# Optimization experiments

Hardware: AMD Instinct MI355X
Metric: run time of the kernel (lower is better)

The kernel has to match this reference:

```python
"""Hybrid bidirectional encoder trunk (DEPTH layers) applied to two request batches that share one set of weights.

Each layer: h = RMSNorm(x). A single combined input projection of h is partitioned into
  mixer A: 2-D neighbourhood attention on the (ROWS, GRID_W) token grid with a learned per-head 2-D relative position bias,
  mixer B: differential attention (two softmax maps, learned lambda, head-wise RMSNorm) with bidirectional ALiBi,
  mixer C: LongNet dilated sliding-window attention, three (window, dilation) head groups combined by softmax denominators, ALiBi,
  one SiLU gate path per mixer (width of that mixer's output) and three per-channel merge gates.
Branch output * SiLU(gate path) is projected to D_MODEL, branches are merged with sigmoid gates, one output projection, residual add.
Final RMSNorm.

Inputs : x_prompt (BATCH, SEQ, D_MODEL), x_sample (DEC_BATCH, DEC_SEQ, D_MODEL), per-layer weights stacked on a leading DEPTH axis.
Outputs: (y_prompt (BATCH, SEQ, D_MODEL), y_sample (DEC_BATCH, DEC_SEQ, D_MODEL)).
"""
import math
import jax, jax.numpy as jnp
from jax import lax
import numpy as np

D_MODEL = 1024
BATCH = 16
SEQ = 2048
DEPTH = 4
DEC_BATCH = 8
DEC_SEQ = 4096

GRID_W = 64
HEAD_DIM = 64
RMS_EPS = 1e-6
NEG_INF = -1e30

NA_HEADS = 8
NA_WIN_ROWS = 8
NA_WIN_COLS = 16
NA_COL_BLOCK = 16
NA_KEY_COLS = NA_COL_BLOCK + NA_WIN_COLS

DIFF_HEADS = 4
DIFF_Q_BLOCK = 128

DIL_PAIRS = ((128, 1), (512, 4), (2048, 16))
DIL_GROUPS = 3
DIL_HEADS = 4
DIL_Q_BLOCK = 64

A_W = NA_HEADS * HEAD_DIM
B_QK = DIFF_HEADS * 2 * HEAD_DIM
B_W = DIFF_HEADS * 2 * HEAD_DIM
C_QKV = DIL_GROUPS * DIL_HEADS * HEAD_DIM
C_W = DIL_HEADS * HEAD_DIM
N_BRANCH = 3
IN_SPLITS = (A_W, A_W, A_W, A_W, B_QK, B_QK, B_W, B_W, C_QKV, C_QKV, C_QKV, C_W, N_BRANCH * D_MODEL)
IN_WIDTH = 4 * A_W + 2 * B_QK + 2 * B_W + 3 * C_QKV + C_W + N_BRANCH * D_MODEL


def rms_norm(x, g):
    xf = x.astype(jnp.float32)
    y = xf * lax.rsqrt(jnp.mean(xf * xf, axis=-1, keepdims=True) + RMS_EPS)
    return (y * g.astype(jnp.float32)).astype(x.dtype)


def alibi_slopes(n):
    return jnp.asarray(2.0 ** (-8.0 * np.arange(1, n + 1) / n), dtype=jnp.float32)


def neighborhood_attention(q, k, v, rpb):
    b, l, h, dh = q.shape
    rows = l // GRID_W
    kh = min(NA_WIN_ROWS, rows)
    n_cb = GRID_W // NA_COL_BLOCK
    qcol = np.arange(GRID_W).reshape(n_cb, NA_COL_BLOCK)
    qstart = np.clip(qcol - NA_WIN_COLS // 2, 0, GRID_W - NA_WIN_COLS)
    kstart = np.clip(np.arange(n_cb) * NA_COL_BLOCK - NA_WIN_COLS // 2, 0, GRID_W - NA_KEY_COLS)
    kcol = kstart[:, None] + np.arange(NA_KEY_COLS)
    col_ok = (kcol[:, None, :] >= qstart[:, :, None]) & (kcol[:, None, :] < qstart[:, :, None] + NA_WIN_COLS)
    col_idx = np.clip(kcol[:, None, :] - qcol[:, :, None] + NA_WIN_COLS - 1, 0, 2 * NA_WIN_COLS - 2)
    mask = jnp.asarray(np.broadcast_to(col_ok[:, None, :, None, :], (n_cb, 1, NA_COL_BLOCK, kh, NA_KEY_COLS)).reshape(n_cb, 1, NA_COL_BLOCK, kh * NA_KEY_COLS))
    row_start = np.clip(np.arange(rows) - kh // 2, 0, rows - kh).astype(np.int32)
    qg = (q * dh ** -0.5).reshape(b, rows, n_cb, NA_COL_BLOCK, h, dh)
    kg = k.reshape(b, rows, GRID_W, h, dh)
    vg = v.reshape(b, rows, GRID_W, h, dh)
    rpb32 = rpb.astype(jnp.float32)

    def one_row(args):
        r, rs = args

        def gather_keys(x):
            x = lax.dynamic_slice_in_dim(x, rs, kh, axis=1)[:, :, kcol]
            return jnp.moveaxis(x, 1, 2).reshape(b, n_cb, kh * NA_KEY_COLS, h, dh)

        kb = gather_keys(kg)
        vb = gather_keys(vg)
        qr = lax.dynamic_index_in_dim(qg, r, axis=1, keepdims=False)
        s = jnp.einsum('bcqhe,bckhe->bchqk', qr, kb).astype(jnp.float32)
        row_off = rs + jnp.arange(kh, dtype=jnp.int32) - r
        bias = rpb32[:, row_off + NA_WIN_ROWS - 1][:, :, col_idx]
        bias = jnp.transpose(bias, (2, 0, 3, 1, 4)).reshape(n_cb, h, NA_COL_BLOCK, kh * NA_KEY_COLS)
        p = jax.nn.softmax(jnp.where(mask, s + bias, NEG_INF), axis=-1).astype(v.dtype)
        return jnp.einsum('bchqk,bckhe->bcqhe', p, vb)

    out = lax.map(one_row, (jnp.arange(rows, dtype=jnp.int32), jnp.asarray(row_start)))
    return jnp.moveaxis(out, 0, 1).reshape(b, l, h * dh)


def diff_attention(q, k, v, lam, slopes, g_diff, lam_init):
    b, l, h, _, dh = q.shape
    nq = l // DIFF_Q_BLOCK
    qb = jnp.moveaxis((q * dh ** -0.5).reshape(b, nq, DIFF_Q_BLOCK, h, 2, dh), 1, 0)
    kpos = jnp.arange(l, dtype=jnp.int32)

    def one_block(args):
        i, qi = args
        s = jnp.einsum('bqhme,bkhme->bhmqk', qi, k).astype(jnp.float32)
        qpos = i * DIFF_Q_BLOCK + jnp.arange(DIFF_Q_BLOCK, dtype=jnp.int32)
        dist = jnp.abs(qpos[:, None] - kpos[None, :]).astype(jnp.float32)
        a = jax.nn.softmax(s - slopes[None, :, None, None, None] * dist, axis=-1)
        w = (a[:, :, 0] - lam * a[:, :, 1]).astype(v.dtype)
        return jnp.einsum('bhqk,bkhe->bqhe', w, v)

    o = lax.map(one_block, (jnp.arange(nq, dtype=jnp.int32), qb))
    o = jnp.moveaxis(o, 0, 1).reshape(b, l, h, 2 * dh)
    o = rms_norm(o, g_diff) * (1.0 - lam_init)
    return o.reshape(b, l, h * 2 * dh)


def dilated_group_attention(q, k, v, window, dilation, slopes):
    b, l, h, dh = q.shape
    n = window // (2 * dilation)
    m = l // dilation
    nb = -(-m // DIL_Q_BLOCK)
    mp = nb * DIL_Q_BLOCK
    span = DIL_Q_BLOCK + 2 * n

    def to_classes(x):
        return jnp.moveaxis(x.reshape(b, m, dilation, h, dh), 2, 1)

    qc = jnp.pad(to_classes(q * dh ** -0.5), ((0, 0), (0, 0), (0, mp - m), (0, 0), (0, 0)))
    qc = qc.reshape(b, dilation, nb, DIL_Q_BLOCK, h, dh)
    pad_k = ((0, 0), (0, 0), (n, mp - m + n), (0, 0), (0, 0))
    idx = np.arange(nb)[:, None] * DIL_Q_BLOCK + np.arange(span)[None, :]
    kb = jnp.pad(to_classes(k), pad_k)[:, :, idx]
    vb = jnp.pad(to_classes(v), pad_k)[:, :, idx]
    s = jnp.einsum('bdnqhe,bdnkhe->bdnhqk', qc, kb).astype(jnp.float32)
    rel = (np.arange(span)[None, :] - n) - np.arange(DIL_Q_BLOCK)[:, None]
    mk = idx - n
    ok = (np.abs(rel)[None] <= n) & (mk[:, None, :] >= 0) & (mk[:, None, :] < m)
    bias = -slopes[:, None, None] * jnp.asarray(dilation * np.abs(rel), dtype=jnp.float32)
    s = jnp.where(jnp.asarray(ok)[None, None, :, None], s + bias[None, None, None], NEG_INF)
    lse = jax.nn.logsumexp(s, axis=-1)
    p = jnp.exp(s - lse[..., None]).astype(v.dtype)
    o = jnp.einsum('bdnhqk,bdnkhe->bdnqhe', p, vb).reshape(b, dilation, mp, h, dh)[:, :, :m]
    o = jnp.moveaxis(o, 1, 2).reshape(b, l, h, dh)
    lse = jnp.moveaxis(lse, -1, -2).reshape(b, dilation, mp, h)[:, :, :m]
    lse = jnp.moveaxis(lse, 1, 2).reshape(b, l, h)
    return o, lse


def dilated_attention(q, k, v, slopes):
    b, l, _, dh = q.shape
    outs, lses = [], []
    for g, (window, dilation) in enumerate(DIL_PAIRS):
        sl = slice(g * DIL_HEADS, (g + 1) * DIL_HEADS)
        o, lse = dilated_group_attention(q[:, :, sl], k[:, :, sl], v[:, :, sl], window, dilation, slopes[sl])
        outs.append(o)
        lses.append(lse)
    wts = jax.nn.softmax(jnp.stack(lses, axis=0), axis=0)
    o = jnp.sum(wts[..., None] * jnp.stack(outs, axis=0).astype(jnp.float32), axis=0)
    return o.astype(q.dtype).reshape(b, l, DIL_HEADS * dh)


def encoder_layer(x, lam_init, g_norm, w_in, b_gate, rpb, lam_qk, g_diff, w_br_a, w_br_b, w_br_c, w_out):
    b, t, _ = x.shape
    h = rms_norm(x, g_norm)
    u = h @ w_in
    offs = [int(o) for o in np.cumsum(IN_SPLITS)[:-1]]
    qa, ka, va, za, qb, kb, vb, zb, qc, kc, vc, zc, gl = jnp.split(u, offs, axis=-1)
    ya = neighborhood_attention(qa.reshape(b, t, NA_HEADS, HEAD_DIM), ka.reshape(b, t, NA_HEADS, HEAD_DIM),
                                va.reshape(b, t, NA_HEADS, HEAD_DIM), rpb)
    lq = lam_qk.astype(jnp.float32)
    lam = jnp.exp(jnp.sum(lq[0] * lq[1])) - jnp.exp(jnp.sum(lq[2] * lq[3])) + lam_init
    yb = diff_attention(qb.reshape(b, t, DIFF_HEADS, 2, HEAD_DIM), kb.reshape(b, t, DIFF_HEADS, 2, HEAD_DIM),
                        vb.reshape(b, t, DIFF_HEADS, 2 * HEAD_DIM), lam, alibi_slopes(DIFF_HEADS), g_diff, lam_init)
    nh_c = DIL_GROUPS * DIL_HEADS
    yc = dilated_attention(qc.reshape(b, t, nh_c, HEAD_DIM), kc.reshape(b, t, nh_c, HEAD_DIM),
                           vc.reshape(b, t, nh_c, HEAD_DIM), alibi_slopes(nh_c))
    pa = (ya * jax.nn.silu(za)) @ w_br_a
    pb = (yb * jax.nn.silu(zb)) @ w_br_b
    pc = (yc * jax.nn.silu(zc)) @ w_br_c
    gates = jax.nn.sigmoid((gl.reshape(b, t, N_BRANCH, D_MODEL) + b_gate).astype(jnp.float32)).astype(x.dtype)
    merged = gates[:, :, 0] * pa + gates[:, :, 1] * pb + gates[:, :, 2] * pc
    return x + merged @ w_out


def trunk(x, g_norm, w_in, b_gate, rpb, lam_qk, g_diff, w_br_a, w_br_b, w_br_c, w_out, g_final):
    for l in range(DEPTH):
        lam_init = 0.8 - 0.6 * math.exp(-0.3 * l)
        x = encoder_layer(x, lam_init, g_norm[l], w_in[l], b_gate[l], rpb[l], lam_qk[l], g_diff[l],
                          w_br_a[l], w_br_b[l], w_br_c[l], w_out[l])
    return rms_norm(x, g_final)


def setup_inputs(seed: int = 0) -> dict:
    key = jax.random.key(seed)
    ks = jax.random.split(key, 13)
    f32 = jnp.float32
    nrm = lambda k_, shape: jax.random.normal(k_, shape, dtype=f32)
    return {
        'x_prompt': nrm(ks[0], (BATCH, SEQ, D_MODEL)),
        'x_sample': nrm(ks[1], (DEC_BATCH, DEC_SEQ, D_MODEL)),
        'g_norm': 1.0 + 0.05 * nrm(ks[2], (DEPTH, D_MODEL)),
        'w_in': nrm(ks[3], (DEPTH, D_MODEL, IN_WIDTH)) * D_MODEL ** -0.5,
        'b_gate': 0.1 * nrm(ks[4], (DEPTH, N_BRANCH, D_MODEL)),
        'rpb': 0.1 * nrm(ks[5], (DEPTH, NA_HEADS, 2 * NA_WIN_ROWS - 1, 2 * NA_WIN_COLS - 1)),
        'lam_qk': 0.1 * nrm(ks[6], (DEPTH, 4, HEAD_DIM)),
        'g_diff': 1.0 + 0.05 * nrm(ks[7], (DEPTH, 2 * HEAD_DIM)),
        'w_br_a': nrm(ks[8], (DEPTH, A_W, D_MODEL)) * A_W ** -0.5,
        'w_br_b': nrm(ks[9], (DEPTH, B_W, D_MODEL)) * B_W ** -0.5,
        'w_br_c': nrm(ks[10], (DEPTH, C_W, D_MODEL)) * C_W ** -0.5,
        'w_out': nrm(ks[11], (DEPTH, D_MODEL, D_MODEL)) * D_MODEL ** -0.5,
        'g_final': 1.0 + 0.05 * nrm(ks[12], (D_MODEL,)),
    }


def reference(x_prompt, x_sample, g_norm, w_in, b_gate, rpb, lam_qk, g_diff, w_br_a, w_br_b, w_br_c, w_out, g_final):
    y_prompt = trunk(x_prompt, g_norm, w_in, b_gate, rpb, lam_qk, g_diff, w_br_a, w_br_b, w_br_c, w_out, g_final)
    y_sample = trunk(x_sample, g_norm, w_in, b_gate, rpb, lam_qk, g_diff, w_br_a, w_br_b, w_br_c, w_out, g_final)
    return (y_prompt, y_sample)
```

## Files before the change

kernel.hip:

```cpp
#include <hip/hip_runtime.h>
#include <hip/hip_cooperative_groups.h>
#include <cstdio>
namespace cg = cooperative_groups;

#define LAS __attribute__((address_space(3)))
typedef unsigned short bf16_t;
typedef short bf16x8 __attribute__((ext_vector_type(8)));
typedef short bf16x4 __attribute__((ext_vector_type(4)));
typedef float f32x4 __attribute__((ext_vector_type(4)));
typedef float f32x16 __attribute__((ext_vector_type(16)));
typedef unsigned u32x4 __attribute__((ext_vector_type(4)));
typedef unsigned u32x2 __attribute__((ext_vector_type(2)));

constexpr int DM = 1024, DEPTH = 4, INW = 9728, UW = 7936, VW = 1792, YW = 1280;
constexpr int TC = 16384, NCHUNK = 4, NTOK = 65536;
constexpr float LOG2E = 1.4426950408889634f;
constexpr float QSCALE = 0.125f * LOG2E;
constexpr int U_QA = 0, U_KA = 512, U_ZA = 1024, U_QB = 1536, U_KB = 2048, U_ZB = 2560, U_QC = 3072, U_KC = 3840, U_ZC = 4608, U_GL = 4864;
constexpr int V_A = 0, V_B = 512, V_C = 1024;

struct Params {
  const float *xp, *xs, *g_norm, *w_in, *b_gate, *rpb, *lam_qk, *g_diff, *w_br_a, *w_br_b, *w_br_c, *w_out, *g_final;
  float* out;
  bf16_t *wt_in, *wt_br, *wt_out, *xb, *u, *vt, *yg, *oc, *merged;
// ... 348 lines not shown
  for (int j = 0; j < 8; ++j) f[j] = tile[(kc * 8 + j) * 65 + n];
  u32x4 pk = {cvt_pk_bf16(f[0], f[1]), cvt_pk_bf16(f[2], f[3]), cvt_pk_bf16(f[4], f[5]), cvt_pk_bf16(f[6], f[7])};
  *(u32x4*)(dst + (size_t)(drow0 + n) * ldd + dk0 + kc * 8) = pk;
  __syncthreads();
}

__device__ __forceinline__ void win_map(int n0, int& dn0, float& sc) {
  sc = 1.0f;
  if (n0 < 512) { dn0 = U_QA + n0; sc = QSCALE; }
  else if (n0 < 1024) dn0 = U_KA + (n0 - 512);
  else if (n0 < 1536) dn0 = UW + V_A + (n0 - 1024);
  else if (n0 < 2048) dn0 = U_ZA + (n0 - 1536);
  else if (n0 < 2560) { dn0 = U_QB + (n0 - 2048); sc = QSCALE; }
  else if (n0 < 3072) dn0 = U_KB + (n0 - 2560);
  else if (n0 < 3584) dn0 = UW + V_B + (n0 - 3072);
  else if (n0 < 4096) dn0 = U_ZB + (n0 - 3584);
  else if (n0 < 4864) { dn0 = U_QC + (n0 - 4096); sc = QSCALE; }
  else if (n0 < 5632) dn0 = U_KC + (n0 - 4864);
  else if (n0 < 6400) dn0 = UW + V_C + (n0 - 5632);
  else if (n0 < 6656) dn0 = U_ZC + (n0 - 6400);
  else dn0 = U_GL + (n0 - 6656);
}

__device__ void phase_prep(const Params& p, LAS float* tile) {
  constexpr int PER = 3008;
  for (int it = blockIdx.x; it < DEPTH * PER; it += gridDim.x) {
    const int l = it / PER; int r = it % PER;
    if (r < 2432) {
      const int kt = r / 152, ntile = r % 152; int dn0; float sc; win_map(ntile * 64, dn0, sc);
      prep_tile(p.w_in + (size_t)l * DM * INW, INW, kt * 64, ntile * 64, p.g_norm + l * DM, sc, p.wt_in + (size_t)l * INW * DM, DM, dn0, kt * 64, tile);
    } else if ((r -= 2432) < 128) {
      const int kt = r / 16, ntile = r % 16;
      prep_tile(p.w_br_a + (size_t)l * 512 * DM, DM, kt * 64, ntile * 64, nullptr, 1.0f, p.wt_br + (size_t)l * DM * YW, YW, ntile * 64, kt * 64, tile);
    } else if ((r -= 128) < 128) {
      const int kt = r / 16, ntile = r % 16;
      prep_tile(p.w_br_b + (size_t)l * 512 * DM, DM, kt * 64, ntile * 64, nullptr, 1.0f, p.wt_br + (size_t)l * DM * YW, YW, ntile * 64, 512 + kt * 64, tile);
    } else if ((r -= 128) < 64) {
      const int kt = r / 16, ntile = r % 16;
      prep_tile(p.w_br_c + (size_t)l * 256 * DM, DM, kt * 64, ntile * 64, nullptr, 1.0f, p.wt_br + (size_t)l * DM * YW, YW, ntile * 64, 1024 + kt * 64, tile);
    } else {
      r -= 64; const int kt = r / 16, ntile = r % 16;
      prep_tile(p.w_out + (size_t)l * DM * DM, DM, kt * 64, ntile * 64, nullptr, 1.0f, p.wt_out + (size_t)l * DM * DM, DM, ntile * 64, kt * 64, tile);
    }
  }
  const int ptid = opaque_tid();
  if (blockIdx.x == 0 && ptid < 64) {
    const int lane = ptid;
    for (int l = 0; l < DEPTH; ++l) {
      const float* lq = p.lam_qk + l * 256;
      float a = lq[lane] * lq[64 + lane], b = lq[128 + lane] * lq[192 + lane];
      for (int o = 32; o >= 1; o >>= 1) { a += __shfl_xor(a, o); b += __shfl_xor(b, o); }
      if (lane == 0) { const float li = 0.8f - 0.6f * expf(-0.3f * (float)l); p.lam[l] = expf(a) - expf(b) + li; p.lam[4 + l] = 1.0f - li; }
    }
  }
}

__device__ void phase_x(const Params& p, int chunk) {
  const float* xin = (chunk < 2) ? p.xp + (size_t)chunk * TC * DM : p.xs + (size_t)(chunk - 2) * TC * DM;
  float* ssq = p.ssq + (size_t)chunk * TC * 16;
  const int tid = opaque_tid(), lane = tid & 63, w = blockIdx.x * 8 + (tid >> 6), nw = gridDim.x * 8;
  for (int row = w; row < TC; row += nw) {
    const float* xr = xin + (size_t)row * DM + lane * 16;
    f32x4 v[4]; float s = 0.f;
#pragma unroll
    for (int i = 0; i < 4; ++i) { v[i] = *(const f32x4*)(xr + i * 4); s += v[i][0] * v[i][0] + v[i][1] * v[i][1] + v[i][2] * v[i][2] + v[i][3] * v[i][3]; }
    for (int o = 32; o >= 1; o >>= 1) s += __shfl_xor(s, o);
    u32x4 p0 = {cvt_pk_bf16(v[0][0], v[0][1]), cvt_pk_bf16(v[0][2], v[0][3]), cvt_pk_bf16(v[1][0], v[1][1]), cvt_pk_bf16(v[1][2], v[1][3])};
    u32x4 p1 = {cvt_pk_bf16(v[2][0], v[2][1]), cvt_pk_bf16(v[2][2], v[2][3]), cvt_pk_bf16(v[3][0], v[3][1]), cvt_pk_bf16(v[3][2], v[3][3])};
    bf16_t* xo = p.xb + (size_t)row * DM + lane * 16;
    *(u32x4*)xo = p0; *(u32x4*)(xo + 8) = p1;
    if (lane < 16) ssq[(size_t)row * 16 + lane] = (lane == 0) ? s : 0.f;
    if (lane == 0) p.rinv[(size_t)chunk * TC + row] = rsqrtf(s * (1.0f / 1024.0f) + 1e-6f);
  }
}

__device__ void phase_rinv(const Params& p, int chunk) {
  const float* ssq = p.ssq + (size_t)chunk * TC * 16; float* rv = p.rinv + (size_t)chunk * TC;
  for (int row = blockIdx.x * 512 + opaque_tid(); row < TC; row += gridDim.x * 512) {
    const f32x4* sp = (const f32x4*)(ssq + (size_t)row * 16);
    const f32x4 a4 = sp[0] + sp[1] + sp[2] + sp[3];
    rv[row] = rsqrtf((a4[0] + a4[1] + a4[2] + a4[3]) * (1.0f / 1024.0f) + 1e-6f);
  }
}

__device__ void phase_final(const Params& p, int chunk) {
  float* x = p.out + (size_t)chunk * TC * DM;
  const float* ssq = p.ssq + (size_t)chunk * TC * 16;
  const int tid = opaque_tid(), lane = tid & 63, w = blockIdx.x * 8 + (tid >> 6), nw = gridDim.x * 8;
  for (int row = w; row < TC; row += nw) {
    const f32x4* sp = (const f32x4*)(ssq + (size_t)row * 16);
    const f32x4 a4 = sp[0] + sp[1] + sp[2] + sp[3];
    const float rinv = rsqrtf((a4[0] + a4[1] + a4[2] + a4[3]) * (1.0f / 1024.0f) + 1e-6f);
    float* xr = x + (size_t)row * DM + lane * 16;
#pragma unroll
    for (int i = 0; i < 4; ++i) { f32x4 v = *(const f32x4*)(xr + i * 4); const f32x4 g = *(const f32x4*)(p.g_final + lane * 16 + i * 4); v = v * rinv * g; *(f32x4*)(xr + i * 4) = v; }
  }
}

__device__ __forceinline__ f32x16 mfma32(bf16x8 a, bf16x8 b, f32x16 c) { return __builtin_amdgcn_mfma_f32_32x32x16_bf16(a, b, c, 0, 0, 0); }
__device__ __forceinline__ bf16x8 ld16(const bf16_t* p) { return *(const bf16x8*)p; }
__device__ __forceinline__ bf16x8 ld8x2(const bf16_t* p0, const bf16_t* p1) { const bf16x4 a = *(const bf16x4*)p0, b = *(const bf16x4*)p1; return __builtin_shufflevector(a, b, 0, 1, 2, 3, 4, 5, 6, 7); }

__device__ __forceinline__ void softmax_tile(f32x16& t, float& m, float& l, float& alpha, bf16x8& p0, bf16x8& p1) {
  float tm = t[0];
#pragma unroll
  for (int i = 1; i < 16; ++i) tm = fmaxf(tm, t[i]);
  tm = fmaxf(tm, __shfl_xor(tm, 32));
  const float mn = fmaxf(m, tm);
  alpha = fexp2(m - mn); m = mn;
  float ls = 0.f;
#pragma unroll
  for (int i = 0; i < 16; ++i) { t[i] = fexp2(t[i] - mn); ls += t[i]; }
  l = l * alpha + ls;
  const u32x4 a = {cvt_pk_bf16(t[0], t[1]), cvt_pk_bf16(t[2], t[3]), cvt_pk_bf16(t[4], t[5]), cvt_pk_bf16(t[6], t[7])};
  const u32x4 b = {cvt_pk_bf16(t[8], t[9]), cvt_pk_bf16(t[10], t[11]), cvt_pk_bf16(t[12], t[13]), cvt_pk_bf16(t[14], t[15])};
  p0 = __builtin_bit_cast(bf16x8, a); p1 = __builtin_bit_cast(bf16x8, b);
}
__device__ __forceinline__ f32x16 zero16() { f32x16 z;
#pragma unroll
  for (int i = 0; i < 16; ++i) z[i] = 0.f; return z; }
__device__ __forceinline__ float silu(float z) { return z * frcp(1.0f + fexp2(-z * LOG2E)); }

constexpr int TB_ROW = 144;
constexpr int KB_BYTES = 64 * TB_ROW;
constexpr int VB_BYTES = 128 * TB_ROW;
constexpr int LDS_K = 0, LDS_V = LDS_K + 2 * KB_BYTES, LDS_ATT_END = LDS_V + 2 * VB_BYTES, LDS_ATT_TOTAL = LDS_ATT_END + 65536;
template <int SIDE>
__device__ __forceinline__ void b_far_subtile(const LAS unsigned char* kb, const LAS unsigned char* vb, int rd, int sub, const bf16x8 (&qf)[4], const f32x16& bp, float slope2, float d0,
                                              float& mrun, float& lrun, f32x16 (&o)[4]) {
  const float base = (SIDE > 0 ? -slope2 : slope2) * d0 - mrun;
  f32x16 sc;
#pragma unroll
  for (int i = 0; i < 16; ++i) sc[i] = SIDE > 0 ? base - bp[i] : base + bp[i];
#pragma unroll
  for (int ks = 0; ks < 4; ++ks) sc = mfma32(*(const LAS bf16x8*)(kb + rd + sub * 32 * TB_ROW + ks * 32), qf[ks], sc);
  float tm = sc[0];
#pragma unroll
  for (int i = 1; i < 16; ++i) tm = fmaxf(tm, sc[i]);
  tm = fmaxf(tm, __shfl_xor(tm, 32));
  if (__builtin_amdgcn_ballot_w64(tm > 0.0f) != 0) {
    const float delta = fmaxf(tm, 0.0f);
    const float al = fexp2(-delta);
    mrun += delta; lrun *= al;
#pragma unroll
    for (int i = 0; i < 16; ++i) sc[i] -= delta;
#pragma unroll
    for (int dt = 0; dt < 4; ++dt) o[dt] *= al;
  }
#pragma unroll
  for (int i = 0; i < 16; ++i) sc[i] = fexp2(sc[i]);
  { const f32x4 a4 = (f32x4){sc[0], sc[1], sc[2], sc[3]} + (f32x4){sc[4], sc[5], sc[6], sc[7]} + (f32x4){sc[8], sc[9], sc[10], sc[11]} + (f32x4){sc[12], sc[13], sc[14], sc[15]};
    lrun += (a4[0] + a4[1]) + (a4[2] + a4[3]); }
  const u32x4 pa = {cvt_pk_bf16(sc[0], sc[1]), cvt_pk_bf16(sc[2], sc[3]), cvt_pk_bf16(sc[4], sc[5]), cvt_pk_bf16(sc[6], sc[7])};
  const u32x4 pb = {cvt_pk_bf16(sc[8], sc[9]), cvt_pk_bf16(sc[10], sc[11]), cvt_pk_bf16(sc[12], sc[13]), cvt_pk_bf16(sc[14], sc[15])};
  const bf16x8 pk0 = __builtin_bit_cast(bf16x8, pa), pk1 = __builtin_bit_cast(bf16x8, pb);
#pragma unroll
  for (int dt = 0; dt < 4; ++dt) {
    o[dt] = mfma32(*(const LAS bf16x8*)(vb + rd + dt * 32 * TB_ROW + (sub * 2) * 32), pk0, o[dt]);
    o[dt] = mfma32(*(const LAS bf16x8*)(vb + rd + dt * 32 * TB_ROW + (sub * 2 + 1) * 32), pk1, o[dt]);
  }
}

__device__ __forceinline__ void attn_b_pass(const Params& p, int L, int seq, int h, int mp, int qblk, int tq, int tid, float slope2, LAS unsigned char* lds, f32x16 (&o)[4], float& linv) {
  const int lane = tid & 63, q = lane & 31, half = lane >> 5;
  const size_t tokbase = (size_t)seq * L;
  bf16x8 qf[4];
  { const bf16_t* qp = p.u + (tokbase + tq) * UW + U_QB + h * 128 + mp * 64 + half * 8;
#pragma unroll
    for (int ks = 0; ks < 4; ++ks) qf[ks] = ld16(qp + ks * 16); }
  const int spart = tid & 7, srow = tid >> 3;
  const bf16_t* kg = p.u + (tokbase + srow) * UW + U_KB + h * 128 + mp * 64 + spart * 8;
  const bf16_t* vg = p.vt + ((size_t)seq * VW + V_B + h * 128 + srow) * L + spart * 8;
  const int kst = srow * TB_ROW + spart * 16;
  const int vst = srow * TB_ROW + ((spart >> 1) * 16 + (spart & 1) * 4) * 2;
  const int rd = q * TB_ROW + half * 16;
#pragma unroll
  for (int dt = 0; dt < 4; ++dt) o[dt] = zero16();
  float mrun = -1e30f, lrun = 0.f;
  f32x16 bp;
#pragma unroll
  for (int i = 0; i < 16; ++i) bp[i] = slope2 * (float)((i >> 2) * 8 + (i & 3));
  const int ntile = L >> 6, t0 = qblk * 4, nR = ntile - t0;
  auto tile_of = [&](int idx) { return idx < nR ? t0 + idx : (t0 - 1) - (idx - nR); };
  bf16x8 krA, vrA0, vrA1, krB, vrB0, vrB1;
  auto gload = [&](int idx, bf16x8& kr, bf16x8& v0, bf16x8& v1) { const int kn = tile_of(idx) * 64; kr = ld16(kg + (size_t)kn * UW); v0 = ld16(vg + kn); v1 = ld16(vg + (size_t)64 * L + kn); };
  auto lwrite = [&](int buf, const bf16x8& kr, const bf16x8& v0, const bf16x8& v1) {
    LAS unsigned char* kb = lds + LDS_K + buf * KB_BYTES; LAS unsigned char* vb = lds + LDS_V + buf * VB_BYTES;
    *(LAS bf16x8*)(kb + kst) = kr;
    *(LAS bf16x4*)(vb + vst) = __builtin_shufflevector(v0, v0, 0, 1, 2, 3); *(LAS bf16x4*)(vb + vst + 16) = __builtin_shufflevector(v0, v0, 4, 5, 6, 7);
    *(LAS bf16x4*)(vb + vst + 64 * TB_ROW) = __builtin_shufflevector(v1, v1, 0, 1, 2, 3); *(LAS bf16x4*)(vb + vst + 64 * TB_ROW + 16) = __builtin_shufflevector(v1, v1, 4, 5, 6, 7);
  };
  auto compute = [&](int idx, int buf) {
    const int k0 = tile_of(idx) * 64;
    const LAS unsigned char* kb = lds + LDS_K + buf * KB_BYTES;
    const LAS unsigned char* vb = lds + LDS_V + buf * VB_BYTES;
    if (idx < 4) {
#pragma unroll
      for (int sub = 0; sub < 2; ++sub) {
        f32x16 sc = zero16();
#pragma unroll
        for (int ks = 0; ks < 4; ++ks) sc = mfma32(*(const LAS bf16x8*)(kb + rd + sub * 32 * TB_ROW + ks * 32), qf[ks], sc);
        const float d0 = (float)(k0 + sub * 32 + half * 4 - tq);
#pragma unroll
        for (int i = 0; i < 16; ++i) sc[i] -= slope2 * fabsf(d0 + (float)((i >> 2) * 8 + (i & 3)));
        float al; bf16x8 pk[2];
        softmax_tile(sc, mrun, lrun, al, pk[0], pk[1]);
        if (__builtin_amdgcn_ballot_w64(al != 1.0f) != 0) {
#pragma unroll
          for (int dt = 0; dt < 4; ++dt) o[dt] *= al;
        }
#pragma unroll
        for (int dt = 0; dt < 4; ++dt)
#pragma unroll
          for (int s2 = 0; s2 < 2; ++s2) o[dt] = mfma32(*(const LAS bf16x8*)(vb + rd + dt * 32 * TB_ROW + (sub * 2 + s2) * 32), pk[s2], o[dt]);
      }
    } else if (idx < nR) {
#pragma unroll
      for (int sub = 0; sub < 2; ++sub) b_far_subtile<1>(kb, vb, rd, sub, qf, bp, slope2, (float)(k0 + sub * 32 + half * 4 - tq), mrun, lrun, o);
    } else {
#pragma unroll
      for (int sub = 0; sub < 2; ++sub) b_far_subtile<-1>(kb, vb, rd, sub, qf, bp, slope2, (float)(k0 + sub * 32 + half * 4 - tq), mrun, lrun, o);
    }
  };
  gload(0, krA, vrA0, vrA1);
  gload(1, krB, vrB0, vrB1);
  lwrite(0, krA, vrA0, vrA1);
  asm volatile("" : "+v"(qf[0]), "+v"(qf[1]), "+v"(qf[2]), "+v"(qf[3]));
  asm volatile("" : "+v"(krB), "+v"(vrB0), "+v"(vrB1));
  __syncthreads();
#pragma unroll 1
  for (int idx = 0; idx < ntile; idx += 2) {
    if (idx + 2 < ntile) gload(idx + 2, krA, vrA0, vrA1);
    compute(idx, 0);
    lwrite(1, krB, vrB0, vrB1);
    __syncthreads();
    if (idx + 3 < ntile) gload(idx + 3, krB, vrB0, vrB1);
    compute(idx + 1, 1);
    if (idx + 2 < ntile) lwrite(0, krA, vrA0, vrA1);
    __syncthreads();
  }
  linv = frcp(lrun + __shfl_xor(lrun, 32));
}
__device__ void attn_b_block(const Params& p, int layer, int L, int seq, int h, int qblk, LAS unsigned char* lds) {
  const int tid = opaque_tid(), lane = tid & 63, wid = __builtin_amdgcn_readfirstlane(tid >> 6);
  const int q = lane & 31, half = lane >> 5;
  const size_t tokbase = (size_t)seq * L;
  const int tq = qblk * 256 + wid * 32 + q;
  const float slope2 = exp2f(-2.0f * (float)(h + 1)) * LOG2E;
  f32x16 o0[4]; float li0, li1;
  LAS u32x4* park = (LAS u32x4*)(lds + LDS_ATT_END) + wid * 512 + lane;
  attn_b_pass(p, L, seq, h, 0, qblk, tq, tid, slope2, lds, o0, li0);
#pragma unroll
  for (int dt = 0; dt < 4; ++dt)
#pragma unroll
    for (int g2 = 0; g2 < 2; ++g2) {
      u32x4 pk;
#pragma unroll
      for (int k = 0; k < 4; ++k) pk[k] = cvt_pk_bf16(o0[dt][g2 * 8 + 2 * k] * li0, o0[dt][g2 * 8 + 2 * k + 1] * li0);
      park[(dt * 2 + g2) * 64] = pk;
    }
  attn_b_pass(p, L, seq, h, 1, qblk, tq, tid, slope2, lds, o0, li1);
  const float c1 = p.lam[layer] * li1;
  const int tid2 = opaque_tid(), half2 = (tid2 >> 5) & 1;
  const size_t tok2 = (size_t)seq * L + qblk * 256 + (tid2 >> 6) * 32 + (tid2 & 31);
  float ss = 0.f;
#pragma unroll
  for (int dt = 0; dt < 4; ++dt)
#pragma unroll
    for (int g2 = 0; g2 < 2; ++g2) {
      const u32x4 pk = park[(dt * 2 + g2) * 64];
#pragma unroll
      for (int k = 0; k < 4; ++k) {
        const float va = bf_lo(pk[k]) - o0[dt][g2 * 8 + 2 * k] * c1, vb = bf_hi(pk[k]) - o0[dt][g2 * 8 + 2 * k + 1] * c1;
        o0[dt][g2 * 8 + 2 * k] = va; o0[dt][g2 * 8 + 2 * k + 1] = vb; ss += va * va + vb * vb;
      }
    }
  ss += __shfl_xor(ss, 32);
  const float rn = rsqrtf(ss * (1.0f / 128.0f) + 1e-6f) * p.lam[4 + layer];
  const float* gd = p.g_diff + layer * 128;
  bf16_t* yrow = p.yg + tok2 * YW + 512 + h * 128;
  const bf16_t* zrow = p.u + tok2 * UW + U_ZB + h * 128;
#pragma unroll
  for (int dt = 0; dt < 4; ++dt)
#pragma unroll
    for (int g4 = 0; g4 < 4; ++g4) {
      const int dim = dt * 32 + g4 * 8 + half2 * 4;
      const u32x2 zr = *(const u32x2*)(zrow + dim);
      const f32x4 gv = *(const f32x4*)(gd + dim);
      const float y0 = o0[dt][g4 * 4 + 0] * rn * gv[0] * silu(bf_lo(zr[0]));
      const float y1 = o0[dt][g4 * 4 + 1] * rn * gv[1] * silu(bf_hi(zr[0]));
      const float y2 = o0[dt][g4 * 4 + 2] * rn * gv[2] * silu(bf_lo(zr[1]));
      const float y3 = o0[dt][g4 * 4 + 3] * rn * gv[3] * silu(bf_hi(zr[1]));
      u32x2 pk = {cvt_pk_bf16(y0, y1), cvt_pk_bf16(y2, y3)};
      *(u32x2*)(yrow + dim) = pk;
    }
}

constexpr int LDS_AK = 0, LDS_AV = LDS_AK + 2 * KB_BYTES, LDS_ATAB = LDS_AV + 2 * KB_BYTES, ATAB_ROW = 128;
__device__ void attn_a_block(const Params& p, int layer, int L, int seq, int h, int r0, LAS unsigned char* lds) {
  const int tid = opaque_tid(), lane = tid & 63, wid = __builtin_amdgcn_readfirstlane(tid >> 6);
  const int q = lane & 31, half = lane >> 5;
  const size_t tokbase = (size_t)seq * L;
  const int rows = L >> 6;
  const int r = r0 + (wid >> 1), cb2 = wid & 1;
  int rs = r - 4; rs = rs < 0 ? 0 : (rs > rows - 8 ? rows - 8 : rs);
  int kr_lo = r0 - 4; kr_lo = kr_lo < 0 ? 0 : (kr_lo > rows - 8 ? rows - 8 : kr_lo);
  int kr_hi = r0 - 1; kr_hi = (kr_hi < 0 ? 0 : (kr_hi > rows - 8 ? rows - 8 : kr_hi)) + 7;
  const int qcol = cb2 * 32 + q, tq = r * 64 + qcol;
  int qstart = qcol - 8; qstart = qstart < 0 ? 0 : (qstart > 48 ? 48 : qstart);
  bf16x8 qf[4];
  { const bf16_t* qp = p.u + (tokbase + tq) * UW + U_QA + h * 64 + half * 8;
#pragma unroll
    for (int ks = 0; ks < 4; ++ks) qf[ks] = ld16(qp + ks * 16); }
  {
    LAS float* tab = (LAS float*)(lds + LDS_ATAB);
    const float* rpb = p.rpb + ((size_t)layer * 8 + h) * 15 * 31;
    for (int idx = tid; idx < 15 * ATAB_ROW; idx += 512) { const int row = idx >> 7, cc = (idx & 127) - 48; tab[idx] = (cc >= 0 && cc <= 30) ? rpb[row * 31 + cc] * LOG2E : 0.f; }
  }
  const int spart = tid & 7, srow = tid >> 3;
  const bf16_t* kg = p.u + (tokbase + srow) * UW + U_KA + h * 64 + spart * 8;
  const bf16_t* vg = p.vt + ((size_t)seq * VW + V_A + h * 64 + srow) * L + spart * 8;
  const int kst = srow * TB_ROW + spart * 16;
  const int vst = srow * TB_ROW + ((spart >> 1) * 16 + (spart & 1) * 4) * 2;
  const int rd = q * TB_ROW + half * 16;
  f32x16 o[2] = {zero16(), zero16()};
  float mrun = -1e30f, lrun = 0.f;
  bf16x8 kr_, vr_;
  kr_ = ld16(kg + (size_t)(kr_lo * 64) * UW); vr_ = ld16(vg + kr_lo * 64);
  *(LAS bf16x8*)(lds + LDS_AK + kst) = kr_;
  *(LAS bf16x4*)(lds + LDS_AV + vst) = __builtin_shufflevector(vr_, vr_, 0, 1, 2, 3); *(LAS bf16x4*)(lds + LDS_AV + vst + 16) = __builtin_shufflevector(vr_, vr_, 4, 5, 6, 7);
  asm volatile("" : "+v"(qf[0]), "+v"(qf[1]), "+v"(qf[2]), "+v"(qf[3]));
  __syncthreads();
#pragma unroll 1
  for (int kr = kr_lo; kr <= kr_hi; ++kr) {
    const int it = kr - kr_lo;
    const bool more = (kr < kr_hi);
    if (more) { kr_ = ld16(kg + (size_t)((kr + 1) * 64) * UW); vr_ = ld16(vg + (kr + 1) * 64); }
    const LAS unsigned char* kb = lds + LDS_AK + (it & 1) * KB_BYTES;
    const LAS unsigned char* vb = lds + LDS_AV + (it & 1) * KB_BYTES;
    if (kr >= rs && kr < rs + 8) {
      const LAS float* trow = (const LAS float*)(lds + LDS_ATAB) + (kr - r + 7) * ATAB_ROW + (half * 4 - qcol + 15 + 48);
#pragma unroll
      for (int seg = 0; seg < 2; ++seg) {
        f32x16 sc = zero16();
#pragma unroll
        for (int ks = 0; ks < 4; ++ks) sc = mfma32(*(const LAS bf16x8*)(kb + rd + seg * 32 * TB_ROW + ks * 32), qf[ks], sc);
#pragma unroll
        for (int ii = 0; ii < 16; ++ii) {
          const int kcol = seg * 32 + (ii >> 2) * 8 + half * 4 + (ii & 3);
          const bool ok = (kcol >= qstart) && (kcol < qstart + 16);
          sc[ii] = ok ? sc[ii] + trow[seg * 32 + (ii >> 2) * 8 + (ii & 3)] : -INFINITY;
        }
        float al; bf16x8 pk[2];
        softmax_tile(sc, mrun, lrun, al, pk[0], pk[1]);
        if (__builtin_amdgcn_ballot_w64(al != 1.0f) != 0) { o[0] *= al; o[1] *= al; }
#pragma unroll
        for (int dt = 0; dt < 2; ++dt)
#pragma unroll
          for (int s2 = 0; s2 < 2; ++s2) o[dt] = mfma32(*(const LAS bf16x8*)(vb + rd + dt * 32 * TB_ROW + (seg * 2 + s2) * 32), pk[s2], o[dt]);
      }
    }
    if (more) {
      LAS unsigned char* kbn = lds + LDS_AK + ((it + 1) & 1) * KB_BYTES; LAS unsigned char* vbn = lds + LDS_AV + ((it + 1) & 1) * KB_BYTES;
      *(LAS bf16x8*)(kbn + kst) = kr_;
      *(LAS bf16x4*)(vbn + vst) = __builtin_shufflevector(vr_, vr_, 0, 1, 2, 3); *(LAS bf16x4*)(vbn + vst + 16) = __builtin_shufflevector(vr_, vr_, 4, 5, 6, 7);
    }
    __syncthreads();
  }
  const float c = frcp(lrun + __shfl_xor(lrun, 32));
  bf16_t* yrow = p.yg + (tokbase + tq) * YW + h * 64;
  const bf16_t* zrow = p.u + (tokbase + tq) * UW + U_ZA + h * 64;
#pragma unroll
  for (int dt = 0; dt < 2; ++dt)
#pragma unroll
    for (int g4 = 0; g4 < 4; ++g4) {
      const int dim = dt * 32 + g4 * 8 + half * 4;
      const u32x2 zr = *(const u32x2*)(zrow + dim);
      const float y0 = o[dt][g4 * 4 + 0] * c * silu(bf_lo(zr[0]));
      const float y1 = o[dt][g4 * 4 + 1] * c * silu(bf_hi(zr[0]));
      const float y2 = o[dt][g4 * 4 + 2] * c * silu(bf_lo(zr[1]));
      const float y3 = o[dt][g4 * 4 + 3] * c * silu(bf_hi(zr[1]));
      u32x2 pk = {cvt_pk_bf16(y0, y1), cvt_pk_bf16(y2, y3)};
      *(u32x2*)(yrow + dim) = pk;
    }
}

__device__ void attn_c_unit(const Params& p, int L, int lshift, int seq, int g, int h, int rr, int mblk, int lane) {
  const int q = lane & 31, half = lane >> 5;
  const size_t tokbase = (size_t)seq * L;
  const int ds = (g == 0) ? 0 : (g == 1 ? 2 : 4), d = 1 << ds, M = L >> ds;
  const int hh = g * 4 + h;
  const int m0 = mblk * 32, mq = m0 + q, tq = mq * d + rr;
  const bf16_t* urow = p.u + (tokbase + tq) * UW;
  bf16x8 qf[4];
#pragma unroll
  for (int ks = 0; ks < 4; ++ks) qf[ks] = ld16(urow + U_QC + hh * 64 + ks * 16 + half * 8);
  f32x16 o[2] = {zero16(), zero16()};
  float mrun = -1e30f, lrun = 0.f;
  const float coef = exp2f(-(2.0f / 3.0f) * (float)(hh + 1)) * (float)d * LOG2E;
  const bf16_t* vbase = p.vt + ((size_t)seq * VW + V_C + hh * 64 + q) * L + (size_t)rr * M;
  bf16x8 kf[5][4];
#pragma unroll
  for (int j = 0; j < 5; ++j) {
    int mkl = m0 - 64 + 32 * j + q; mkl = mkl < 0 ? 0 : (mkl > M - 1 ? M - 1 : mkl);
    const bf16_t* kp = p.u + (tokbase + (size_t)mkl * d + rr) * UW + U_KC + hh * 64 + half * 8;
#pragma unroll
    for (int ks = 0; ks < 4; ++ks) kf[j][ks] = ld16(kp + ks * 16);
  }
  bf16x8 vf[2][2][2];
  auto load_v = [&](int j, bf16x8 (&dst)[2][2]) {
#pragma unroll
    for (int dt = 0; dt < 2; ++dt)
#pragma unroll
      for (int s2 = 0; s2 < 2; ++s2) {
        int pa = m0 - 64 + 32 * j + s2 * 16 + half * 4, pb = pa + 8;
        pa = pa < 0 ? 0 : (pa > M - 4 ? M - 4 : pa); pb = pb < 0 ? 0 : (pb > M - 4 ? M - 4 : pb);
        const bf16_t* vp = vbase + (size_t)(dt * 32) * L;
        dst[dt][s2] = ld8x2(vp + pa, vp + pb);
      }
  };
  load_v(0, vf[0]);
#pragma unroll
  for (int j = 0; j < 5; ++j) {
    if (j + 1 < 5) load_v(j + 1, vf[(j + 1) & 1]);
    const int mk0 = m0 - 64 + 32 * j;
    if (mk0 + 32 <= 0 || mk0 >= M) continue;
    f32x16 s = zero16();
#pragma unroll
    for (int ks = 0; ks < 4; ++ks) s = mfma32(kf[j][ks], qf[ks], s);
#pragma unroll
    for (int ii = 0; ii < 16; ++ii) {
      const int mk = mk0 + (ii >> 2) * 8 + half * 4 + (ii & 3);
      const int rel = mk - mq; const int ar = rel < 0 ? -rel : rel;
      const bool ok = (mk >= 0) && (mk < M) && (ar <= 64);
      s[ii] = ok ? s[ii] - coef * (float)ar : -INFINITY;
    }
    float alpha; bf16x8 pk[2];
    softmax_tile(s, mrun, lrun, alpha, pk[0], pk[1]);
#pragma unroll
    for (int dt = 0; dt < 2; ++dt) {
      o[dt] *= alpha;
#pragma unroll
      for (int s2 = 0; s2 < 2; ++s2) o[dt] = mfma32(vf[j & 1][dt][s2], pk[s2], o[dt]);
    }
  }
  const float lt = lrun + __shfl_xor(lrun, 32);
  const float c = frcp(lt);
  bf16_t* orow = p.oc + (tokbase + tq) * 768 + hh * 64;
#pragma unroll
  for (int dt = 0; dt < 2; ++dt)
#pragma unroll
    for (int g4 = 0; g4 < 4; ++g4) {
      const int dim = dt * 32 + g4 * 8 + half * 4;
      u32x2 pk = {cvt_pk_bf16(o[dt][g4 * 4 + 0] * c, o[dt][g4 * 4 + 1] * c), cvt_pk_bf16(o[dt][g4 * 4 + 2] * c, o[dt][g4 * 4 + 3] * c)};
      *(u32x2*)(orow + dim) = pk;
    }
  if (half == 0) p.lse[(tokbase + tq) * 12 + hh] = mrun + log2f(lt);
}

constexpr int CV_ROW = 784;
constexpr int LDS_CK = 0, LDS_CV = 384 * TB_ROW;
__device__ void attn_c_block(const Params& p, int L, int lshift, int seq, int g, int h, int pblk, LAS unsigned char* lds) {
  const int tid = opaque_tid(), lane = tid & 63, wid = __builtin_amdgcn_readfirstlane(tid >> 6);
  const int q = lane & 31, half = lane >> 5;
  const size_t tokbase = (size_t)seq * L;
  const int ds = (g == 0) ? 0 : (g == 1 ? 2 : 4), d = 1 << ds, M = L >> ds;
  const int hh = g * 4 + h;
  const int p0 = pblk * 256;
  {
    const int part = tid & 7;
#pragma unroll
    for (int c = 0; c < 6; ++c) {
      const int row = (tid >> 3) + c * 64;
      int pp = p0 - 64 + row; pp = pp < 0 ? 0 : (pp > L - 1 ? L - 1 : pp);
      const int tok = ((pp & (M - 1)) << ds) + (pp >> (lshift - ds));
      const bf16x8 v = ld16(p.u + (tokbase + tok) * UW + U_KC + hh * 64 + part * 8);
      *(LAS bf16x8*)(lds + LDS_CK + row * TB_ROW + part * 16) = v;
    }
#pragma unroll
    for (int c = 0; c < 6; ++c) {
      const int idx = tid + c * 512, dim = idx / 48, c8 = idx % 48;
      int pp = p0 - 64 + c8 * 8; pp = pp < 0 ? 0 : (pp > L - 8 ? L - 8 : pp);
      const bf16x8 v = ld16(p.vt + ((size_t)seq * VW + V_C + hh * 64 + dim) * L + pp);
      LAS unsigned char* dst = lds + LDS_CV + dim * CV_ROW + ((c8 >> 1) * 16 + (c8 & 1) * 4) * 2;
      *(LAS bf16x4*)dst = __builtin_shufflevector(v, v, 0, 1, 2, 3); *(LAS bf16x4*)(dst + 16) = __builtin_shufflevector(v, v, 4, 5, 6, 7);
    }
  }
  const int pw = p0 + wid * 32;
  const int rr = pw >> (lshift - ds), m0 = pw & (M - 1), mq = m0 + q, tq = mq * d + rr;
  bf16x8 qf[4];
  { const bf16_t* qp = p.u + (tokbase + tq) * UW + U_QC + hh * 64 + half * 8;
#pragma unroll
    for (int ks = 0; ks < 4; ++ks) qf[ks] = ld16(qp + ks * 16); }
  f32x16 o[2] = {zero16(), zero16()};
  float mrun = -1e30f, lrun = 0.f;
  const float coef = exp2f(-(2.0f / 3.0f) * (float)(hh + 1)) * (float)d * LOG2E;
  __syncthreads();
#pragma unroll
  for (int j = 0; j < 5; ++j) {
    const int mk0 = m0 - 64 + 32 * j;
    if (mk0 + 32 <= 0 || mk0 >= M) continue;
    const LAS unsigned char* kb = lds + LDS_CK + ((wid + j) * 32 + q) * TB_ROW + half * 16;
    f32x16 sc = zero16();
#pragma unroll
    for (int ks = 0; ks < 4; ++ks) sc = mfma32(*(const LAS bf16x8*)(kb + ks * 32), qf[ks], sc);
#pragma unroll
    for (int ii = 0; ii < 16; ++ii) {
      const int mk = mk0 + (ii >> 2) * 8 + half * 4 + (ii & 3);
      const int rel = mk - mq; const int ar = rel < 0 ? -rel : rel;
      const bool ok = (mk >= 0) && (mk < M) && (ar <= 64);
      sc[ii] = ok ? sc[ii] - coef * (float)ar : -INFINITY;
    }
    float alpha; bf16x8 pk[2];
    softmax_tile(sc, mrun, lrun, alpha, pk[0], pk[1]);
#pragma unroll
    for (int dt = 0; dt < 2; ++dt) {
      o[dt] *= alpha;
#pragma unroll
      for (int s2 = 0; s2 < 2; ++s2)
        o[dt] = mfma32(*(const LAS bf16x8*)(lds + LDS_CV + (dt * 32 + q) * CV_ROW + ((wid + j) * 32 + s2 * 16) * 2 + half * 16), pk[s2], o[dt]);
    }
  }
  __syncthreads();
  const float lt = lrun + __shfl_xor(lrun, 32);
  const float c = frcp(lt);
  bf16_t* orow = p.oc + (tokbase + tq) * 768 + hh * 64;
#pragma unroll
  for (int dt = 0; dt < 2; ++dt)
#pragma unroll
    for (int g4 = 0; g4 < 4; ++g4) {
      const int dim = dt * 32 + g4 * 8 + half * 4;
      u32x2 pk = {cvt_pk_bf16(o[dt][g4 * 4 + 0] * c, o[dt][g4 * 4 + 1] * c), cvt_pk_bf16(o[dt][g4 * 4 + 2] * c, o[dt][g4 * 4 + 3] * c)};
      *(u32x2*)(orow + dim) = pk;
    }
  if (half == 0) p.lse[(tokbase + tq) * 12 + hh] = mrun + log2f(lt);
}

__device__ void phase_attn(const Params& p, int layer, int L, int lshift, LAS unsigned char* lds) {
  const int tiles = L >> 5;
  const int nseq = TC >> lshift;
  const int nw = gridDim.x * 8;
  int w, lane;
  { const int qblks = L >> 8, npairs = nseq * 4, nunits = npairs * qblks;
    for (int b = blockIdx.x; b < nunits; b += gridDim.x) {
      int pair, qblk;
      if ((gridDim.x & 7) == 0 && (npairs & 7) == 0 && nunits == (int)gridDim.x) { const int xcd = b & 7, j = b >> 3; pair = xcd * (npairs >> 3) + j / qblks; qblk = j % qblks; }
      else { pair = b / qblks; qblk = b % qblks; }
      attn_b_block(p, layer, L, pair >> 2, pair & 3, qblk, lds);
    }
  }
  { const int tid = opaque_tid(); lane = tid & 63; w = blockIdx.x * 8 + __builtin_amdgcn_readfirstlane(tid >> 6); }
  {
  { const int rgs = L >> 8, nunits = nseq * 8 * rgs;
    for (int b = blockIdx.x; b < nunits; b += gridDim.x) { const int sh = b / rgs, rg = b % rgs; attn_a_block(p, layer, L, sh >> 3, sh & 7, rg * 4, lds); }
  }
  { const int tid = opaque_tid(); lane = tid & 63; w = blockIdx.x * 8 + __builtin_amdgcn_readfirstlane(tid >> 6); }
  { const int pbs = L >> 8, nunits = nseq * 12 * pbs;
    for (int b = blockIdx.x; b < nunits; b += gridDim.x) {
      const int pblk = b % pbs, sgh = b / pbs;
      const int seq = sgh / 12, gh = sgh % 12;
      attn_c_block(p, L, lshift, seq, gh >> 2, gh & 3, pblk, lds);
    }
  }
  }
}

__device__ void phase_combine(const Params& p) {
  const int gt = blockIdx.x * 512 + opaque_tid(), ngt = gridDim.x * 512;
  for (int it = gt; it < TC * 32; it += ngt) {
    const int tok = it >> 5, sub = it & 31, h = sub >> 3, d8 = (sub & 7) * 8;
    const float* ls = p.lse + (size_t)tok * 12;
    const float l0 = ls[h], l1 = ls[4 + h], l2 = ls[8 + h];
    const float mx = fmaxf(l0, fmaxf(l1, l2));
    const float w0 = fexp2(l0 - mx), w1 = fexp2(l1 - mx), w2 = fexp2(l2 - mx);
    const float inv = frcp(w0 + w1 + w2);
    const bf16_t* ob = p.oc + (size_t)tok * 768 + h * 64 + d8;
    const u32x4 a = *(const u32x4*)ob, b = *(const u32x4*)(ob + 256), c = *(const u32x4*)(ob + 512);
    const u32x4 z = *(const u32x4*)(p.u + (size_t)tok * UW + U_ZC + h * 64 + d8);
    u32x4 r;
#pragma unroll
    for (int k = 0; k < 4; ++k) {
      const float vlo = (w0 * bf_lo(a[k]) + w1 * bf_lo(b[k]) + w2 * bf_lo(c[k])) * inv * silu(bf_lo(z[k]));
      const float vhi = (w0 * bf_hi(a[k]) + w1 * bf_hi(b[k]) + w2 * bf_hi(c[k])) * inv * silu(bf_hi(z[k]));
      r[k] = cvt_pk_bf16(vlo, vhi);
    }
    *(u32x4*)(p.yg + (size_t)tok * YW + 1024 + h * 64 + d8) = r;
  }
}


#define XB_TMO      128
#define XB_XCNT(j)  (256  + 64 * (j))
#define XB_XSUB(j)  (1280 + 64 * (j))
#define XB_XGEN(j)  (2304 + 64 * (j))
#define XB_TOP      3328
#define XB_TOPGEN   3392
#define XCD_BAR_WORDS 3456
#define XB_SPIN_CAP (1u << 18)
__device__ __forceinline__ unsigned xb_ld(unsigned* p)              { return __hip_atomic_load(p, __ATOMIC_RELAXED, __HIP_MEMORY_SCOPE_AGENT); }
__device__ __forceinline__ unsigned xb_add(unsigned* p, unsigned v) { return __hip_atomic_fetch_add(p, v, __ATOMIC_RELAXED, __HIP_MEMORY_SCOPE_AGENT); }
__device__ __forceinline__ unsigned xb_xcc_id() { return (unsigned)__builtin_amdgcn_s_getreg((3 << 11) | 20) & 0xFu; }
#define XB_SPIN(cond, bar) do { unsigned _sp = 0; while (cond) { __builtin_amdgcn_s_sleep(1); \
    if ((++_sp & 255u) == 0u) { if (xb_ld(&(bar)[XB_TMO])) break; if (_sp > XB_SPIN_CAP) { atomicAdd(&(bar)[XB_TMO], 1u); break; } } } } while (0)
struct XcdBarrier { unsigned* bar; unsigned x; volatile LAS unsigned* st; };
__device__ __forceinline__ XcdBarrier xcd_barrier_post(unsigned* bar, volatile LAS unsigned* st) {
  XcdBarrier b; b.bar = bar; b.x = xb_xcc_id(); b.st = st;
  if (opaque_tid() == 0) (void)xb_add(&bar[XB_XCNT(b.x)], 1u);
  return b;
}
__device__ __forceinline__ void xcd_barrier_complete(unsigned* bar, unsigned x, unsigned& nloc, unsigned& nx) {
  const unsigned G = gridDim.x * gridDim.y * gridDim.z;
  unsigned sum, cnt, mine, sp = 0u;
  for (;;) {
    sum = 0u; cnt = 0u; mine = 0u;
#pragma unroll
    for (unsigned j = 0; j < 16; ++j) { const unsigned c = xb_ld(&bar[XB_XCNT(j)]); sum += c; cnt += (c > 0u) ? 1u : 0u; mine = (j == x) ? c : mine; }
    if (sum == G) break;
    __builtin_amdgcn_s_sleep(1);
    if ((++sp & 255u) == 0u) { if (xb_ld(&bar[XB_TMO])) break; if (sp > XB_SPIN_CAP) { atomicAdd(&bar[XB_TMO], 1u); break; } }
  }
  nloc = mine > 0u ? mine : 1u; nx = cnt > 0u ? cnt : 1u;
}
__device__ __forceinline__ void xcd_barrier(const XcdBarrier& b) {
  asm volatile("s_waitcnt vmcnt(0)" ::: "memory");
  __syncthreads();
  if (opaque_tid() == 0) {
    unsigned* bar = b.bar;
    __builtin_amdgcn_s_waitcnt(0);
    unsigned nloc = b.st[0], nx = b.st[1];
    if (nloc == 0u) { xcd_barrier_complete(bar, b.x, nloc, nx); b.st[0] = nloc; b.st[1] = nx; }
    const unsigned old = xb_add(&bar[XB_XSUB(b.x)], 1u);
    const unsigned gen = old / nloc;
    if (old + 1u == (gen + 1u) * nloc) {
      __builtin_amdgcn_fence(__ATOMIC_RELEASE, "agent");
      asm volatile("s_waitcnt vmcnt(0)" ::: "memory");
      const unsigned og = xb_add(&bar[XB_TOP], 1u);
      const unsigned tg = og / nx;
      if (og + 1u == (tg + 1u) * nx) xb_add(&bar[XB_TOPGEN], 1u);
      else XB_SPIN(xb_ld(&bar[XB_TOPGEN]) == tg, bar);
      __builtin_amdgcn_fence(__ATOMIC_ACQUIRE, "agent");
      xb_add(&bar[XB_XGEN(b.x)], 1u);
      asm volatile("s_waitcnt vmcnt(0)" ::: "memory");
    } else {
      XB_SPIN(xb_ld(&bar[XB_XGEN(b.x)]) == gen, bar);
      __builtin_amdgcn_fence(__ATOMIC_ACQUIRE, "agent");
      asm volatile("s_waitcnt vmcnt(0)" ::: "memory");
    }
  }
  __syncthreads();
}

constexpr int DYN_LDS_BYTES = LDS_ATT_TOTAL > pg8::STAGE_BYTES ? LDS_ATT_TOTAL : pg8::STAGE_BYTES;
__global__ void __launch_bounds__(512) fwd_megakernel(Params p) {
  extern __shared__ __attribute__((aligned(16))) unsigned char smem[];
  __shared__ __attribute__((aligned(16))) unsigned xb_words[4];
  cg::grid_group grid = cg::this_grid();
  if (threadIdx.x == 0) { xb_words[0] = 0u; xb_words[1] = 0u; xb_words[2] = 0u; xb_words[3] = 0u; }
  if ((threadIdx.x & 63) == 0) g_wid_table[hw_wave_slot()] = (int)(threadIdx.x >> 6);
  __syncthreads();
  const XcdBarrier xb = xcd_barrier_post(p.bar, (volatile LAS unsigned*)xb_words);
#define GSYNC() xcd_barrier(xb)
  LAS unsigned char* lds = (LAS unsigned char*)smem;
  phase_prep(p, (LAS float*)smem);
  phase_x(p, 0);
  grid.sync();
  for (int chunk = 0; chunk < NCHUNK; ++chunk) {
    const int L = chunk < 2 ? 2048 : 4096, lshift = chunk < 2 ? 11 : 12;
    const float* xin = (chunk < 2) ? p.xp + (size_t)chunk * TC * DM : p.xs + (size_t)(chunk - 2) * TC * DM;
// ... 84 lines not shown
```

Before: 13.83 ms.

## Remap neighborhood-attention waves to 2x16 query tiles over a 32-column key window

Each wave now handles a 2-row by 16-column patch of queries instead of 32 consecutive columns in one row. Because such a patch only needs a 32-column key span per key row, each key row takes one 32-wide score tile instead of two, roughly halving the QK and PV MFMA work and the softmax work. The V tile is now stored in LDS with a plain 16-byte write, and the reorder moves to the read side as two 8-byte reads combined into one MFMA operand. Row validity is now checked per lane, because the two query rows can cover slightly different key-row ranges.

```diff
diff --git a/kernel.hip b/kernel.hip
--- a/kernel.hip
+++ b/kernel.hip
@@ -674,11 +674,14 @@
   const int q = lane & 31, half = lane >> 5;
   const size_t tokbase = (size_t)seq * L;
   const int rows = L >> 6;
-  const int r = r0 + (wid >> 1), cb2 = wid & 1;
-  int rs = r - 4; rs = rs < 0 ? 0 : (rs > rows - 8 ? rows - 8 : rs);
+  const int ra = r0 + (wid >> 2) * 2, c0 = (wid & 3) * 16;
+  int kstart = c0 - 8; kstart = kstart < 0 ? 0 : (kstart > 32 ? 32 : kstart);
+  const int qrow = ra + (q >> 4), qcol = c0 + (q & 15), tq = qrow * 64 + qcol;
+  int rsq = qrow - 4; rsq = rsq < 0 ? 0 : (rsq > rows - 8 ? rows - 8 : rsq);
+  int rsa = ra - 4; rsa = rsa < 0 ? 0 : (rsa > rows - 8 ? rows - 8 : rsa);
+  int rsb = ra - 3; rsb = rsb < 0 ? 0 : (rsb > rows - 8 ? rows - 8 : rsb);
   int kr_lo = r0 - 4; kr_lo = kr_lo < 0 ? 0 : (kr_lo > rows - 8 ? rows - 8 : kr_lo);
   int kr_hi = r0 - 1; kr_hi = (kr_hi < 0 ? 0 : (kr_hi > rows - 8 ? rows - 8 : kr_hi)) + 7;
-  const int qcol = cb2 * 32 + q, tq = r * 64 + qcol;
   int qstart = qcol - 8; qstart = qstart < 0 ? 0 : (qstart > 48 ? 48 : qstart);
   bf16x8 qf[4];
   { const bf16_t* qp = p.u + (tokbase + tq) * UW + U_QA + h * 64 + half * 8;
@@ -693,14 +696,15 @@
   const bf16_t* kg = p.u + (tokbase + srow) * UW + U_KA + h * 64 + spart * 8;
   const bf16_t* vg = p.vt + ((size_t)seq * VW + V_A + h * 64 + srow) * L + spart * 8;
   const int kst = srow * TB_ROW + spart * 16;
-  const int vst = srow * TB_ROW + ((spart >> 1) * 16 + (spart & 1) * 4) * 2;
-  const int rd = q * TB_ROW + half * 16;
+  const int vst = srow * TB_ROW + spart * 16;
+  const int krd = (kstart + q) * TB_ROW + half * 16;
+  const int vrd = q * TB_ROW + (kstart + half * 4) * 2;
   f32x16 o[2] = {zero16(), zero16()};
   float mrun = -1e30f, lrun = 0.f;
   bf16x8 kr_, vr_;
   kr_ = ld16(kg + (size_t)(kr_lo * 64) * UW); vr_ = ld16(vg + kr_lo * 64);
   *(LAS bf16x8*)(lds + LDS_AK + kst) = kr_;
-  *(LAS bf16x4*)(lds + LDS_AV + vst) = __builtin_shufflevector(vr_, vr_, 0, 1, 2, 3); *(LAS bf16x4*)(lds + LDS_AV + vst + 16) = __builtin_shufflevector(vr_, vr_, 4, 5, 6, 7);
+  *(LAS bf16x8*)(lds + LDS_AV + vst) = vr_;
   asm volatile("" : "+v"(qf[0]), "+v"(qf[1]), "+v"(qf[2]), "+v"(qf[3]));
   __syncthreads();
 #pragma unroll 1
@@ -710,32 +714,34 @@
     if (more) { kr_ = ld16(kg + (size_t)((kr + 1) * 64) * UW); vr_ = ld16(vg + (kr + 1) * 64); }
     const LAS unsigned char* kb = lds + LDS_AK + (it & 1) * KB_BYTES;
     const LAS unsigned char* vb = lds + LDS_AV + (it & 1) * KB_BYTES;
-    if (kr >= rs && kr < rs + 8) {
-      const LAS float* trow = (const LAS float*)(lds + LDS_ATAB) + (kr - r + 7) * ATAB_ROW + (half * 4 - qcol + 15 + 48);
-#pragma unroll
-      for (int seg = 0; seg < 2; ++seg) {
-        f32x16 sc = zero16();
-#pragma unroll
-        for (int ks = 0; ks < 4; ++ks) sc = mfma32(*(const LAS bf16x8*)(kb + rd + seg * 32 * TB_ROW + ks * 32), qf[ks], sc);
-#pragma unroll
-        for (int ii = 0; ii < 16; ++ii) {
-          const int kcol = seg * 32 + (ii >> 2) * 8 + half * 4 + (ii & 3);
-          const bool ok = (kcol >= qstart) && (kcol < qstart + 16);
-          sc[ii] = ok ? sc[ii] + trow[seg * 32 + (ii >> 2) * 8 + (ii & 3)] : -INFINITY;
+    if (kr >= rsa && kr < rsb + 8) {
+      const bool rowok = (kr >= rsq) && (kr < rsq + 8);
+      int trow_i = kr - qrow + 7; trow_i = trow_i < 0 ? 0 : (trow_i > 14 ? 14 : trow_i);
+      const LAS float* trow = (const LAS float*)(lds + LDS_ATAB) + trow_i * ATAB_ROW + (kstart + half * 4 - qcol + 15 + 48);
+      f32x16 sc = zero16();
+#pragma unroll
+      for (int ks = 0; ks < 4; ++ks) sc = mfma32(*(const LAS bf16x8*)(kb + krd + ks * 32), qf[ks], sc);
+#pragma unroll
+      for (int ii = 0; ii < 16; ++ii) {
+        const int kcol = kstart + (ii >> 2) * 8 + half * 4 + (ii & 3);
+        const bool ok = rowok && (kcol >= qstart) && (kcol < qstart + 16);
+        sc[ii] = ok ? sc[ii] + trow[(ii >> 2) * 8 + (ii & 3)] : -INFINITY;
+      }
+      float al; bf16x8 pk[2];
+      softmax_tile(sc, mrun, lrun, al, pk[0], pk[1]);
+      if (__builtin_amdgcn_ballot_w64(al != 1.0f) != 0) { o[0] *= al; o[1] *= al; }
+#pragma unroll
+      for (int dt = 0; dt < 2; ++dt)
+#pragma unroll
+        for (int s2 = 0; s2 < 2; ++s2) {
+          const LAS unsigned char* vp = vb + vrd + dt * 32 * TB_ROW + s2 * 32;
+          const bf16x4 va = *(const LAS bf16x4*)vp, vc = *(const LAS bf16x4*)(vp + 16);
+          o[dt] = mfma32(__builtin_shufflevector(va, vc, 0, 1, 2, 3, 4, 5, 6, 7), pk[s2], o[dt]);
         }
-        float al; bf16x8 pk[2];
-        softmax_tile(sc, mrun, lrun, al, pk[0], pk[1]);
-        if (__builtin_amdgcn_ballot_w64(al != 1.0f) != 0) { o[0] *= al; o[1] *= al; }
-#pragma unroll
-        for (int dt = 0; dt < 2; ++dt)
-#pragma unroll
-          for (int s2 = 0; s2 < 2; ++s2) o[dt] = mfma32(*(const LAS bf16x8*)(vb + rd + dt * 32 * TB_ROW + (seg * 2 + s2) * 32), pk[s2], o[dt]);
-      }
     }
     if (more) {
-      LAS unsigned char* kbn = lds + LDS_AK + ((it + 1) & 1) * KB_BYTES; LAS unsigned char* vbn = lds + LDS_AV + ((it + 1) & 1) * KB_BYTES;
-      *(LAS bf16x8*)(kbn + kst) = kr_;
-      *(LAS bf16x4*)(vbn + vst) = __builtin_shufflevector(vr_, vr_, 0, 1, 2, 3); *(LAS bf16x4*)(vbn + vst + 16) = __builtin_shufflevector(vr_, vr_, 4, 5, 6, 7);
+      *(LAS bf16x8*)(lds + LDS_AK + ((it + 1) & 1) * KB_BYTES + kst) = kr_;
+      *(LAS bf16x8*)(lds + LDS_AV + ((it + 1) & 1) * KB_BYTES + vst) = vr_;
     }
     __syncthreads();
   }
```

New measurement: 13.56 ms. Within noise of the previous version (-1.9%).
